# Kernel optimization log

Measured on AMD Instinct MI355X. Metric: run time of the kernel, lower is better.

Reference implementation:

```python
import math
import jax, jax.numpy as jnp
from jax import lax
import numpy as np

D_MODEL = 1024
BATCH = 16
SEQ = 256
DEPTH = 2
DEC_BATCH = 4
DEC_SEQ = 1024
PAST_LEN = 256

GRID_W = 64
HEAD_DIM = 64
N_EVEN = (DEPTH + 1) // 2
N_ODD = DEPTH // 2
A_HEADS = 8
A_KV_HEADS = 2
A_GROUP = A_HEADS // A_KV_HEADS
B_HEADS = 8
B_DK = 64
B_DV = 64
C_HEADS = 4
C_VDIM = 2 * HEAD_DIM
D_HEADS = 8
D_KV_HEADS = 2
D_GROUP = D_HEADS // D_KV_HEADS
WINDOW = 128
Q_BLOCK = 128
RET_CHUNK = 128
ROPE_BASE = 10000.0
ROPE_PAIRS = HEAD_DIM // 4
EVEN_WIDTHS = (A_HEADS * HEAD_DIM, A_KV_HEADS * HEAD_DIM, A_KV_HEADS * HEAD_DIM,
               B_HEADS * B_DK, B_HEADS * B_DK, B_HEADS * B_DV, B_HEADS * B_DV)
EVEN_IN = A_HEADS * HEAD_DIM + 2 * A_KV_HEADS * HEAD_DIM + 2 * B_HEADS * B_DK + 2 * B_HEADS * B_DV
ODD_WIDTHS = (C_HEADS * 2 * HEAD_DIM, C_HEADS * 2 * HEAD_DIM, C_HEADS * C_VDIM,
              D_HEADS * HEAD_DIM, D_KV_HEADS * HEAD_DIM, D_KV_HEADS * HEAD_DIM)
ODD_IN = 4 * C_HEADS * HEAD_DIM + C_HEADS * C_VDIM + D_HEADS * HEAD_DIM + 2 * D_KV_HEADS * HEAD_DIM
MIX_WIDTH = A_HEADS * HEAD_DIM + B_HEADS * B_DV
PEER_HEADS = 8
PEER_NKEYS = 128
PEER_N = PEER_NKEYS * PEER_NKEYS
PEER_TOPK = 16
PEER_QDIM = 256
PEER_HALF = PEER_QDIM // 2
PEER_BLOCK = 128
EPS = 1e-6
NEG_INF = -1e30
F32 = jnp.float32


def rmsnorm(x, g):
    xf = x.astype(F32)
    y = xf * lax.rsqrt(jnp.mean(xf * xf, axis=-1, keepdims=True) + EPS)
    return (y * g.astype(F32)).astype(x.dtype)


def head_norm(x):
    xf = x.astype(F32)
    mu = jnp.mean(xf, axis=-1, keepdims=True)
    var = jnp.mean(jnp.square(xf - mu), axis=-1, keepdims=True)
    return (xf - mu) * lax.rsqrt(var + EPS)


def ada(x, gain, shift, scale):
    return rmsnorm(x, gain) * (1.0 + scale[:, None, :]) + shift[:, None, :]


def split_cols(t, widths):
    points, acc = [], 0
    for w in widths[:-1]:
        acc += w
        points.append(acc)
    return jnp.split(t, points, axis=-1)


def to_heads(t, n_heads):
    bsz, L, _ = t.shape
    return t.reshape(bsz, L, n_heads, -1).transpose(0, 2, 1, 3)


def axial_rope_tables(n_tokens):
    rows = n_tokens // GRID_W
    row = jnp.repeat(jnp.arange(rows, dtype=F32), GRID_W)
    col = jnp.tile(jnp.arange(GRID_W, dtype=F32), rows)
    inv = ROPE_BASE ** (-jnp.arange(ROPE_PAIRS, dtype=F32) / ROPE_PAIRS)
    ang = jnp.concatenate([row[:, None] * inv, col[:, None] * inv], axis=-1)
    return jnp.cos(ang), jnp.sin(ang)


def apply_rope(x, cos, sin):
    half = x.shape[-1] // 2
    x1 = x[..., :half].astype(F32)
    x2 = x[..., half:].astype(F32)
    return jnp.concatenate([x1 * cos - x2 * sin, x1 * sin + x2 * cos], axis=-1).astype(x.dtype)


def block_attn(q, k, v, sink=None):
    bsz, hkv, grp, lq, d = q.shape
    nb = lq // Q_BLOCK
    scale = d ** -0.5
    qs = jnp.moveaxis(q.reshape(bsz, hkv, grp, nb, Q_BLOCK, d), 3, 0)

    def one_block(qb):
        s = jnp.einsum('bhgqd,bhkd->bhgqk', qb, k).astype(F32) * scale
        if sink is not None:
            s0 = jnp.broadcast_to(sink.astype(F32)[None, :, :, None, None], (bsz, hkv, grp, Q_BLOCK, 1))
            s = jnp.concatenate([s0, s], axis=-1)
        p = jax.nn.softmax(s, axis=-1)
        if sink is not None:
            p = p[..., 1:]
        return jnp.einsum('bhgqk,bhkd->bhgqd', p.astype(v.dtype), v)

    o = lax.map(one_block, qs)
    return jnp.moveaxis(o, 0, 3).reshape(bsz, hkv, grp, lq, d)


def diff_attn(q, k, v, lam):
    bsz, h, _, lq, d = q.shape
    nb = lq // Q_BLOCK
    qs = jnp.moveaxis(q.reshape(bsz, h, 2, nb, Q_BLOCK, d), 3, 0)

    def one_block(qb):
        s = jnp.einsum('bhcqd,bhckd->bhcqk', qb, k).astype(F32) * (d ** -0.5)
        p = jax.nn.softmax(s, axis=-1)
        a = p[:, :, 0] - lam * p[:, :, 1]
        return jnp.einsum('bhqk,bhkv->bhqv', a.astype(v.dtype), v)

    o = lax.map(one_block, qs)
    return jnp.moveaxis(o, 0, 2).reshape(bsz, h, lq, v.shape[-1])


def window_attn(q, k, v, k_ctx, v_ctx, sink):
    bsz, hkv, grp, L, d = q.shape
    nb = L // Q_BLOCK
    lc = k_ctx.shape[2]
    scale = d ** -0.5
    qb = q.reshape(bsz, hkv, grp, nb, Q_BLOCK, d)

    def band(t):
        tp = jnp.pad(t, ((0, 0), (0, 0), (Q_BLOCK, Q_BLOCK), (0, 0))).reshape(bsz, hkv, nb + 2, Q_BLOCK, d)
        return jnp.concatenate([tp[:, :, :-2], tp[:, :, 1:-1], tp[:, :, 2:]], axis=3)

    kb, vb = band(k), band(v)
    qi = jnp.arange(Q_BLOCK)
    kj = jnp.arange(3 * Q_BLOCK)
    rel = qi[:, None] + Q_BLOCK - kj[None, :]
    key_pos = jnp.arange(nb)[:, None] * Q_BLOCK - Q_BLOCK + kj[None, :]
    mask = (jnp.abs(rel) <= WINDOW)[None] & ((key_pos >= 0) & (key_pos < L))[:, None, :]
    s_band = jnp.where(mask, jnp.einsum('bhgnqd,bhnkd->bhgnqk', qb, kb).astype(F32) * scale, NEG_INF)
    s_ctx = jnp.einsum('bhgnqd,bhcd->bhgnqc', qb, k_ctx).astype(F32) * scale
    s_sink = jnp.broadcast_to(sink.astype(F32)[None, :, :, None, None, None], (bsz, hkv, grp, nb, Q_BLOCK, 1))
    p = jax.nn.softmax(jnp.concatenate([s_sink, s_ctx, s_band], axis=-1), axis=-1)
    o = (jnp.einsum('bhgnqc,bhcd->bhgnqd', p[..., 1:1 + lc].astype(v.dtype), v_ctx)
         + jnp.einsum('bhgnqk,bhnkd->bhgnqd', p[..., 1 + lc:].astype(v.dtype), vb))
    return o.reshape(bsz, hkv, grp, L, d)


def retention(q, k, v, log_gamma, s0, inclusive):
    bsz, h, L, _ = q.shape
    dv = v.shape[-1]
    n = L // RET_CHUNK
    idx = jnp.arange(RET_CHUNK, dtype=F32)
    diff = idx[:, None] - idx[None, :]
    keep = (diff >= 0) if inclusive else (diff > 0)
    intra = jnp.where(keep, jnp.exp(jnp.where(keep, diff, 0.0) * log_gamma[:, None, None]), 0.0)
    q_dec = jnp.exp((idx + 1.0) * log_gamma[:, None])
    k_dec = jnp.exp((RET_CHUNK - 1.0 - idx) * log_gamma[:, None])
    c_dec = jnp.exp(RET_CHUNK * log_gamma)

    def chunks(t):
        return jnp.moveaxis(t.astype(F32).reshape(bsz, h, n, RET_CHUNK, t.shape[-1]), 2, 0)

    def step(s, blk):
        qc, kc, vc = blk
        o = (jnp.einsum('bhqk,bhkv->bhqv', jnp.einsum('bhqd,bhkd->bhqk', qc, kc) * intra, vc)
             + jnp.einsum('bhqd,bhdv->bhqv', qc * q_dec[..., None], s))
        s = s * c_dec[:, None, None] + jnp.einsum('bhkd,bhkv->bhdv', kc * k_dec[..., None], vc)
        return s, o

    s, o = lax.scan(step, s0.astype(F32), (chunks(q), chunks(k), chunks(v)))
    return jnp.moveaxis(o, 0, 2).reshape(bsz, h, L, dv), s


def even_mixer(h, w_in, w_out, q_gain, k_gain, decay_fwd, decay_bwd, cache):
    bsz, L, _ = h.shape
    aq, ak, av, rq, rk, rv, rg = split_cols(h @ w_in, EVEN_WIDTHS)
    aq = rmsnorm(aq.reshape(bsz, L, A_KV_HEADS, A_GROUP, HEAD_DIM), q_gain).transpose(0, 2, 3, 1, 4)
    ak = rmsnorm(ak.reshape(bsz, L, A_KV_HEADS, HEAD_DIM), k_gain).transpose(0, 2, 1, 3)
    av = av.reshape(bsz, L, A_KV_HEADS, HEAD_DIM).transpose(0, 2, 1, 3)
    rq = to_heads(rq, B_HEADS)
    rk = to_heads(rk, B_HEADS) * (B_DK ** -0.5)
    rv = to_heads(rv, B_HEADS)
    lg_f = jax.nn.log_sigmoid(decay_fwd.astype(F32))
    lg_b = jax.nn.log_sigmoid(decay_bwd.astype(F32))
    if cache is None:
        a_out = block_attn(aq, ak, av)
        s0_f = jnp.zeros((bsz, B_HEADS, B_DK, B_DV), F32)
        s0_b = jnp.zeros((bsz, B_HEADS, B_DK, B_DV), F32)
    else:
        ck, cv, s0_f, s0_b = cache
        cos, sin = axial_rope_tables(L)
        a_out = block_attn(apply_rope(aq, cos, sin),
                           jnp.concatenate([ck, apply_rope(ak, cos, sin)], axis=2),
                           jnp.concatenate([cv, av], axis=2))
    o_f, s_f = retention(rq, rk, rv, lg_f, s0_f, True)
    o_b, s_b = retention(rq[:, :, ::-1], rk[:, :, ::-1], rv[:, :, ::-1], lg_b, s0_b, False)
    r = head_norm(o_f + o_b[:, :, ::-1]).astype(h.dtype)
    r = r.transpose(0, 2, 1, 3).reshape(bsz, L, B_HEADS * B_DV) * jax.nn.silu(rg)
    a_out = a_out.transpose(0, 3, 1, 2, 4).reshape(bsz, L, A_HEADS * HEAD_DIM)
    out = jnp.concatenate([a_out, r], axis=-1) @ w_out
    if cache is None:
        return out, (ak, av, s_f.astype(h.dtype), s_b.astype(h.dtype))
    return out, None


def odd_mixer(h, w_in, w_out, lq1, lk1, lq2, lk2, subln, sink, lam_init, cache):
    bsz, L, _ = h.shape
    cq, ck, cv, dq, dk, dv = split_cols(h @ w_in, ODD_WIDTHS)
    cq = cq.reshape(bsz, L, C_HEADS, 2, HEAD_DIM).transpose(0, 2, 3, 1, 4)
    ck = ck.reshape(bsz, L, C_HEADS, 2, HEAD_DIM).transpose(0, 2, 3, 1, 4)
    cv = cv.reshape(bsz, L, C_HEADS, C_VDIM).transpose(0, 2, 1, 3)
    dq = dq.reshape(bsz, L, D_KV_HEADS, D_GROUP, HEAD_DIM).transpose(0, 2, 3, 1, 4)
    dk = dk.reshape(bsz, L, D_KV_HEADS, HEAD_DIM).transpose(0, 2, 1, 3)
    dv = dv.reshape(bsz, L, D_KV_HEADS, HEAD_DIM).transpose(0, 2, 1, 3)
    lam = (jnp.exp(jnp.sum(lq1.astype(F32) * lk1.astype(F32)))
           - jnp.exp(jnp.sum(lq2.astype(F32) * lk2.astype(F32))) + lam_init)
    sink = sink.reshape(D_KV_HEADS, D_GROUP)
    if cache is None:
        c_out = diff_attn(cq, ck, cv, lam)
        d_out = block_attn(dq, dk, dv, sink)
        new_ctx = (ck.reshape(bsz, 2 * C_HEADS, L, HEAD_DIM), cv, dk, dv)
    else:
# ... rest of the reference not shown
```

## Files before the change

kernel.hip:

```cpp
#include <hip/hip_runtime.h>
#include <hip/hip_cooperative_groups.h>
#include <cstdio>
namespace cg = cooperative_groups;

#ifndef MULTI_LAUNCH
#define MULTI_LAUNCH 0
#endif

typedef unsigned short u16;
typedef __attribute__((ext_vector_type(8))) short bf16x8;
typedef __attribute__((ext_vector_type(16))) float f32x16;
typedef __attribute__((ext_vector_type(4))) unsigned u32x4;

#define DEV __device__ __forceinline__

constexpr size_t OUT_AK = 8388608, OUT_AV = 8912896, OUT_RF = 9437184, OUT_RB = 9961472,
                 OUT_CK = 10485760, OUT_CV = 12582912, OUT_DK = 14680064, OUT_DV = 15204352;
constexpr float LAM_INIT = 0.35550906f;

struct Params {
  const float *xp, *xs, *c, *cctx, *cak, *cav, *srf, *srb, *cck, *ccv, *cdk, *cdv;
  const float *mod_w, *mod_b, *norm_mix, *norm_ffn, *norm_final;
  const float *ev_w_in, *ev_w_out, *a_q_norm, *a_k_norm, *rdf, *rdb;
  const float *od_w_in, *od_w_out, *lq1, *lk1, *lq2, *lk2, *subln, *dsink;
// ... 127 lines not shown
    sm[k * 65 + c4] = v.x; sm[k * 65 + c4 + 1] = v.y; sm[k * 65 + c4 + 2] = v.z; sm[k * 65 + c4 + 3] = v.w;
  }
  __syncthreads();
  int n = t >> 2, kc = (t & 3) * 16;
  unsigned pk[8];
#pragma unroll
  for (int j = 0; j < 8; j++) pk[j] = pack2(sm[(kc + 2 * j) * 65 + n], sm[(kc + 2 * j + 1) * 65 + n]);
  uint4* dst = (uint4*)(Wt + (size_t)(n0 + n) * 1024 + k0 + kc);
  dst[0] = make_uint4(pk[0], pk[1], pk[2], pk[3]);
  dst[1] = make_uint4(pk[4], pk[5], pk[6], pk[7]);
  __syncthreads();
}
DEV void conv_item(const float* __restrict__ src, u16* __restrict__ dst) {
  int t = threadIdx.x;
#pragma unroll
  for (int i = 0; i < 8; i++) {
    int e = (i * 256 + t) * 8;
    float4 a = *(const float4*)(src + e), b = *(const float4*)(src + e + 4);
    *(uint4*)(dst + e) = make_uint4(pack2(a.x, a.y), pack2(a.z, a.w), pack2(b.x, b.y), pack2(b.z, b.w));
  }
}
DEV void prep_mod(const Params& p, int it, float* sm) {
  int l = it / 96, n0 = (it % 96) * 64; int t = threadIdx.x;
  float* sc = sm;
  for (int i = t; i < 5120; i += 256) {
    int b = i >> 10, k = i & 1023;
    float v = (b == 0) ? p.cctx[k] : p.c[(b - 1) * 1024 + k];
    sc[i] = silu_f(v);
  }
  __syncthreads();
  int col = t & 63, kg = t >> 6;
  float a0 = 0, a1 = 0, a2 = 0, a3 = 0, a4 = 0;
  const float* w = p.mod_w + (size_t)l * 1024 * 6144 + n0 + col;
  for (int k0 = kg; k0 < 1024; k0 += 32) {
    float wv[8];
#pragma unroll
    for (int u = 0; u < 8; u++) wv[u] = w[(size_t)(k0 + 4 * u) * 6144];
#pragma unroll
    for (int u = 0; u < 8; u++) {
      int k = k0 + 4 * u;
      a0 += sc[k] * wv[u]; a1 += sc[1024 + k] * wv[u]; a2 += sc[2048 + k] * wv[u]; a3 += sc[3072 + k] * wv[u]; a4 += sc[4096 + k] * wv[u];
    }
  }
  float* red = sm + 5120;
  red[(kg * 5 + 0) * 64 + col] = a0; red[(kg * 5 + 1) * 64 + col] = a1; red[(kg * 5 + 2) * 64 + col] = a2;
  red[(kg * 5 + 3) * 64 + col] = a3; red[(kg * 5 + 4) * 64 + col] = a4;
  __syncthreads();
  if (t < 64) {
#pragma unroll
    for (int b = 0; b < 5; b++) {
      float s = red[(0 * 5 + b) * 64 + t] + red[(1 * 5 + b) * 64 + t] + red[(2 * 5 + b) * 64 + t] + red[(3 * 5 + b) * 64 + t];
      p.MOD()[(size_t)(l * 5 + b) * 6144 + n0 + t] = s + p.mod_b[l * 6144 + n0 + t];
    }
  }
  __syncthreads();
}
DEV void prep_cache(const Params& p, int it) {
  const float* src; u16* dst;
  if (it < 8)       { int ch = it;      src = p.cak + (size_t)ch * 16384; dst = p.KA() + (size_t)4096 * 2 * 64 + (size_t)ch * 1280 * 64; }
  else if (it < 16) { int ch = it - 8;  src = p.cav + (size_t)ch * 16384; dst = p.VA() + (size_t)4096 * 2 * 64 + (size_t)ch * 1280 * 64; }
  else if (it < 48) { int ch = it - 16; src = p.cck + (size_t)ch * 16384; dst = p.KC() + (size_t)4096 * 8 * 64 + (size_t)ch * 1280 * 64; }
  else if (it < 80) { int ch = (it - 48) >> 1, hf = (it - 48) & 1;
                      src = p.ccv + (size_t)ch * 32768 + hf * 16384; dst = p.VC() + (size_t)4096 * 4 * 128 + (size_t)ch * 1280 * 128 + hf * 16384; }
  else if (it < 88) { int ch = it - 80; src = p.cdk + (size_t)ch * 16384; dst = p.KD() + (size_t)4096 * 2 * 64 + (size_t)ch * 1280 * 64; }
  else              { int ch = it - 88; src = p.cdv + (size_t)ch * 16384; dst = p.VD() + (size_t)4096 * 2 * 64 + (size_t)ch * 1280 * 64; }
  conv_item(src, dst);
}
DEV void prep_rope(const Params& p, int it) {
  for (int i = 0; i < 16; i++) {
    int idx = it * 4096 + i * 256 + threadIdx.x;
    int tpos = idx >> 5, a = idx & 31;
    float pos = (a < 16) ? (float)(tpos >> 6) : (float)(tpos & 63);
    float inv = exp2f(-(float)(a & 15) * (13.287712379549449f / 16.f));
    float ang = pos * inv;
    p.ROPEC()[idx] = __cosf(ang); p.ROPES()[idx] = __sinf(ang);
  }
}
constexpr int PREP_T0 = 704, PREP_T1 = PREP_T0 + 256, PREP_T2 = PREP_T1 + 576, PREP_T3 = PREP_T2 + 256, PREP_T4 = PREP_T3 + 1024;
constexpr int PREP_U = PREP_T4 + 2048, PREP_V = PREP_U + 2048, PREP_SK = PREP_V + 32, PREP_CA = PREP_SK + 96, PREP_RO = PREP_CA + 8, PREP_MOD = PREP_RO + 192;
DEV void phase_prep(const Params& p, int bid, int nb, char* smem) {
  float* sm = (float*)smem;
  for (int it0 = bid; it0 < PREP_MOD; it0 += nb) {
    int it = (it0 < 192) ? (PREP_RO + it0) : (it0 - 192);
    if (it < PREP_T0) prep_transpose(p.ev_w_in, 2816, p.WT_EVIN(), it, sm);
    else if (it < PREP_T1) prep_transpose(p.ev_w_out, 1024, p.WT_EVOUT(), it - PREP_T0, sm);
    else if (it < PREP_T2) prep_transpose(p.od_w_in, 2304, p.WT_ODIN(), it - PREP_T1, sm);
    else if (it < PREP_T3) prep_transpose(p.od_w_out, 1024, p.WT_ODOUT(), it - PREP_T2, sm);
    else if (it < PREP_T4) { int j = it - PREP_T3; int l = j >> 9; prep_transpose(p.peer_wq + (size_t)l * 1024 * 2048, 2048, p.WT_PQ() + (size_t)l * 2048 * 1024, j & 511, sm); }
    else if (it < PREP_U) prep_quant<true>(p.peer_u, p.U8(), p.SU(), (it - PREP_T4) * 16);
    else if (it < PREP_V) prep_quant<false>(p.peer_v, p.V8(), p.SV(), (it - PREP_U) * 16);
    else if (it < PREP_SK) { size_t o = (size_t)(it - PREP_V) * 16384; conv_item(p.peer_sk + o, p.SUBK() + o); }
    else if (it < PREP_CA) prep_cache(p, it - PREP_SK);
    else if (it < PREP_RO) prep_rope(p, it - PREP_CA);
    else prep_mod(p, it - PREP_RO, sm);
  }
}

DEV void phase_ada(const Params& p, int layer, const float* __restrict__ gain, int shift_i, int scale_i, bool from_input, int bid, int nb) {
  int wave = threadIdx.x >> 6, lane = threadIdx.x & 63;
  for (int T = bid * 4 + wave; T < 8192; T += nb * 4) {
    const float* xr = from_input ? (T < 4096 ? p.xp + (size_t)T * 1024 : p.xs + (size_t)(T - 4096) * 1024) : p.X() + (size_t)T * 1024;
    int mb = T < 4096 ? 0 : 1 + ((T - 4096) >> 10);
    const float* md = p.MOD() + (size_t)(layer * 5 + mb) * 6144;
    float4 v[4]; float ss = 0;
#pragma unroll
    for (int i = 0; i < 4; i++) { v[i] = *(const float4*)(xr + (i * 64 + lane) * 4); ss += v[i].x * v[i].x + v[i].y * v[i].y + v[i].z * v[i].z + v[i].w * v[i].w; }
    ss = wave_sum(ss);
    float rstd = rsqrtf(ss * (1.f / 1024.f) + 1e-6f);
#pragma unroll
    for (int i = 0; i < 4; i++) {
      int col = (i * 64 + lane) * 4;
      float4 g = *(const float4*)(gain + col), sh = *(const float4*)(md + shift_i * 1024 + col), sc = *(const float4*)(md + scale_i * 1024 + col);
      float y0 = v[i].x * rstd * g.x * (1.f + sc.x) + sh.x, y1 = v[i].y * rstd * g.y * (1.f + sc.y) + sh.y;
      float y2 = v[i].z * rstd * g.z * (1.f + sc.z) + sh.z, y3 = v[i].w * rstd * g.w * (1.f + sc.w) + sh.w;
      *(uint2*)(p.H() + (size_t)T * 1024 + col) = make_uint2(pack2(y0, y1), pack2(y2, y3));
    }
  }
}

#define GLOAD8(PA, PB) \
  ra0 = *(const u32x4*)(PA); ra1 = *(const u32x4*)((PA) + sa32); ra2 = *(const u32x4*)((PA) + 2 * sa32); ra3 = *(const u32x4*)((PA) + 3 * sa32); \
  rb0 = *(const u32x4*)(PB); rb1 = *(const u32x4*)((PB) + sb32); rb2 = *(const u32x4*)((PB) + 2 * sb32); rb3 = *(const u32x4*)((PB) + 3 * sb32);
#define GLOAD8N(PA, PB) \
  na0 = *(const u32x4*)(PA); na1 = *(const u32x4*)((PA) + sa32); na2 = *(const u32x4*)((PA) + 2 * sa32); na3 = *(const u32x4*)((PA) + 3 * sa32); \
  nb0 = *(const u32x4*)(PB); nb1 = *(const u32x4*)((PB) + sb32); nb2 = *(const u32x4*)((PB) + 2 * sb32); nb3 = *(const u32x4*)((PB) + 3 * sb32);
#define GSTORE8(BUF) { u16* wa_ = (u16*)(smem + (BUF) * 36864) + lrow * 72 + lkc; u16* wb_ = wa_ + 128 * 72; \
  *(u32x4*)(wa_) = ra0; *(u32x4*)(wa_ + 32 * 72) = ra1; *(u32x4*)(wa_ + 64 * 72) = ra2; *(u32x4*)(wa_ + 96 * 72) = ra3; \
  *(u32x4*)(wb_) = rb0; *(u32x4*)(wb_ + 32 * 72) = rb1; *(u32x4*)(wb_ + 64 * 72) = rb2; *(u32x4*)(wb_ + 96 * 72) = rb3; }
DEV void gemm_tile(const u16* __restrict__ A, int lda, const u16* __restrict__ B, int ldb, int K, char* smem, f32x16 (&acc)[2][2]) {
  int t = threadIdx.x, lane = t & 63, wave = t >> 6, r = lane & 31, h = lane >> 5;
  int wm = wave >> 1, wn = wave & 1;
  int lrow = t >> 3, lkc = (t & 7) * 8;
  const u16* ap = A + (size_t)lrow * lda + lkc;
  const u16* bp = B + (size_t)lrow * ldb + lkc;
  size_t sa32 = (size_t)32 * lda, sb32 = (size_t)32 * ldb;
  u32x4 ra0, ra1, ra2, ra3, rb0, rb1, rb2, rb3;
  u32x4 na0, na1, na2, na3, nb0, nb1, nb2, nb3;
  int nk = K >> 6;
#define GSTORE8N(BUF) { u16* wa_ = (u16*)(smem + (BUF) * 36864) + lrow * 72 + lkc; u16* wb_ = wa_ + 128 * 72; \
  *(u32x4*)(wa_) = na0; *(u32x4*)(wa_ + 32 * 72) = na1; *(u32x4*)(wa_ + 64 * 72) = na2; *(u32x4*)(wa_ + 96 * 72) = na3; \
  *(u32x4*)(wb_) = nb0; *(u32x4*)(wb_ + 32 * 72) = nb1; *(u32x4*)(wb_ + 64 * 72) = nb2; *(u32x4*)(wb_ + 96 * 72) = nb3; }
#define GCOMPUTE(BUF) { const u16* sA = (const u16*)(smem + (BUF) * 36864); const u16* sB = sA + 128 * 72; \
    _Pragma("unroll") for (int kk = 0; kk < 4; kk++) { \
      bf16x8 a0 = *(const bf16x8*)(sA + (wm * 64 + r) * 72 + kk * 16 + h * 8); \
      bf16x8 a1 = *(const bf16x8*)(sA + (wm * 64 + 32 + r) * 72 + kk * 16 + h * 8); \
      bf16x8 b0 = *(const bf16x8*)(sB + (wn * 64 + r) * 72 + kk * 16 + h * 8); \
      bf16x8 b1 = *(const bf16x8*)(sB + (wn * 64 + 32 + r) * 72 + kk * 16 + h * 8); \
      acc[0][0] = mfma32(a0, b0, acc[0][0]); acc[0][1] = mfma32(a0, b1, acc[0][1]); \
      acc[1][0] = mfma32(a1, b0, acc[1][0]); acc[1][1] = mfma32(a1, b1, acc[1][1]); } }
  GLOAD8(ap, bp)
  __syncthreads();
  GSTORE8(0)
  if (nk > 1) { GLOAD8(ap + 64, bp + 64) }
  na0 = ra0; na1 = ra1; na2 = ra2; na3 = ra3; nb0 = rb0; nb1 = rb1; nb2 = rb2; nb3 = rb3;
  __syncthreads();
  for (int kt = 0; kt < nk; kt += 2) {
    if (kt + 2 < nk) { GLOAD8N(ap + (kt + 2) * 64, bp + (kt + 2) * 64) }
    GCOMPUTE(0)
    if (kt + 1 < nk) { GSTORE8(1) }
    __syncthreads();
    if (kt + 1 < nk) {
      if (kt + 3 < nk) { GLOAD8(ap + (kt + 3) * 64, bp + (kt + 3) * 64) }
      GCOMPUTE(1)
      if (kt + 2 < nk) { GSTORE8N(0) }
      __syncthreads();
    }
  }
  __syncthreads();
  float* Cs = (float*)smem;
#pragma unroll
  for (int i = 0; i < 2; i++)
#pragma unroll
    for (int j = 0; j < 2; j++)
#pragma unroll
      for (int g = 0; g < 16; g++)
        Cs[(wm * 64 + i * 32 + (g & 3) + 8 * (g >> 2) + 4 * h) * 128 + wn * 64 + j * 32 + r] = acc[i][j][g];
  __syncthreads();
}

DEV bool xcd_tile(int li, int bid, int NTl, int& mt, int& nt) {
  if (li >= 8 * NTl) return false;
  mt = 8 * (bid & 7) + (li & 7); nt = li >> 3; return true;
}
template <class Epi>
DEV void gemm_phase(const u16* A, int lda, const u16* Bt, int ldb, int K, int MT, int NTl, int bid, int nb, char* smem, Epi epi) {
  if ((nb & 7) == 0 && MT == 64) {
    int mt, nt;
    for (int li = bid >> 3; xcd_tile(li, bid, NTl, mt, nt); li += nb >> 3) {
      f32x16 acc[2][2];
      zero16(acc[0][0]); zero16(acc[0][1]); zero16(acc[1][0]); zero16(acc[1][1]);
      gemm_tile(A + (size_t)mt * 128 * lda, lda, Bt + (size_t)nt * 128 * ldb, ldb, K, smem, acc);
      epi(mt * 128, nt * 128, (const float*)smem);
    }
  } else {
    for (int it = bid; it < MT * NTl; it += nb) {
      int mt = it / NTl, nt = it % NTl;
      f32x16 acc[2][2];
      zero16(acc[0][0]); zero16(acc[0][1]); zero16(acc[1][0]); zero16(acc[1][1]);
// ... 403 lines not shown
        }
    },
    [&](int ti, int sub, f32x16& st) {});
  if (smp) {
    for (int dir = 0; dir < 2; dir++) {
      const float* S0 = (dir == 0 ? p.srf : p.srb) + (size_t)(b * 8 + hh) * 4096;
      float rs = dir == 0 ? exp2f(lf2 * (float)(qpos + 1)) : exp2f(lb2 * (float)(L - qpos));
      __syncthreads();
      load_ident_k(sK);
      load_state_v(S0, sVT);
      __syncthreads();
      attn_compute<64>(qf, o, sK, sVT, [&](f32x16 (&st)[2]) {
#pragma unroll
        for (int sub = 0; sub < 2; sub++)
#pragma unroll
          for (int g = 0; g < 16; g++) st[sub][g] *= rs;
      });
    }
  }
  float sum = 0.f;
#pragma unroll
  for (int ds = 0; ds < 2; ds++)
#pragma unroll
    for (int g = 0; g < 16; g++) sum += o[ds][g];
  sum += __shfl_xor(sum, 32);
  float mean = sum * (1.f / 64.f);
  float vs = 0.f;
#pragma unroll
  for (int ds = 0; ds < 2; ds++)
#pragma unroll
    for (int g = 0; g < 16; g++) { float dlt = o[ds][g] - mean; vs += dlt * dlt; }
  vs += __shfl_xor(vs, 32);
  float rstd = rsqrtf(vs * (1.f / 64.f) + 1e-6f);
  int T = Tq0 + wave * 32 + r;
#pragma unroll
  for (int ds = 0; ds < 2; ds++)
#pragma unroll
    for (int g4 = 0; g4 < 4; g4++) {
      int d0 = ds * 32 + 8 * g4 + 4 * h;
      uint2 gt = *(const uint2*)(p.SG() + (size_t)T * 512 + hh * 64 + d0);
      float y0 = (o[ds][4 * g4] - mean) * rstd * bflo(gt.x), y1 = (o[ds][4 * g4 + 1] - mean) * rstd * bfhi(gt.x);
      float y2 = (o[ds][4 * g4 + 2] - mean) * rstd * bflo(gt.y), y3 = (o[ds][4 * g4 + 3] - mean) * rstd * bfhi(gt.y);
      *(uint2*)(p.MIX() + (size_t)T * 1024 + 512 + hh * 64 + d0) = make_uint2(pack2(y0, y1), pack2(y2, y3));
    }
}
DEV void ret_state_job(const Params& p, int b, int hh, int dir, char* smem) {
  u16* sKk = (u16*)smem; u16* sVv = sKk + 64 * 64;
  int t = threadIdx.x;
  const u16* kb = p.RK() + kvoff(false, b, hh, 0, 8, 64, 1024, 0);
  const u16* vb = p.RV() + kvoff(false, b, hh, 0, 8, 64, 1024, 0);
  float xx = dir == 0 ? p.rdf[hh] : p.rdb[hh];
  float lg2 = -log1pf(__expf(-xx)) * 1.4426950408889634f;
  int dk = t >> 2, dvc = (t & 3) * 16;
  float acc[16];
#pragma unroll
  for (int i = 0; i < 16; i++) acc[i] = 0.f;
  for (int ch = 0; ch < 4; ch++) {
    __syncthreads();
#pragma unroll
    for (int i = 0; i < 2; i++) {
      int c = t + 256 * i;
      *(uint4*)(sKk + c * 8) = *(const uint4*)(kb + (size_t)ch * 4096 + c * 8);
      *(uint4*)(sVv + c * 8) = *(const uint4*)(vb + (size_t)ch * 4096 + c * 8);
    }
    __syncthreads();
    for (int jj = 0; jj < 64; jj++) {
      int j = ch * 64 + jj;
      float w = exp2f(lg2 * (float)(dir == 0 ? 255 - j : j));
      float kv = bf2f(sKk[jj * 64 + dk]) * w;
      const uint4* vp = (const uint4*)(sVv + jj * 64 + dvc);
      uint4 v0 = vp[0], v1 = vp[1];
      acc[0] += kv * bflo(v0.x); acc[1] += kv * bfhi(v0.x); acc[2] += kv * bflo(v0.y); acc[3] += kv * bfhi(v0.y);
      acc[4] += kv * bflo(v0.z); acc[5] += kv * bfhi(v0.z); acc[6] += kv * bflo(v0.w); acc[7] += kv * bfhi(v0.w);
      acc[8] += kv * bflo(v1.x); acc[9] += kv * bfhi(v1.x); acc[10] += kv * bflo(v1.y); acc[11] += kv * bfhi(v1.y);
      acc[12] += kv * bflo(v1.z); acc[13] += kv * bfhi(v1.z); acc[14] += kv * bflo(v1.w); acc[15] += kv * bfhi(v1.w);
    }
  }
  float* dst = p.out + (dir == 0 ? OUT_RF : OUT_RB) + ((size_t)(b * 8 + hh) * 64 + dk) * 64 + dvc;
#pragma unroll
  for (int i = 0; i < 4; i++) *(float4*)(dst + 4 * i) = make_float4(acc[4 * i], acc[4 * i + 1], acc[4 * i + 2], acc[4 * i + 3]);
}

DEV void phase_attn0(const Params& p, int bid, int nb, char* smem) {
  for (int it = bid; it < 1280; it += nb) {
    if (it < 256) {
      int b = it >> 6, hq = (it >> 3) & 7, qb = it & 7; int kvh = hq >> 2;
      f32x16 o[2];
      int Tq0 = 4096 + b * 1024 + qb * 128;
      attn_softmax_job<64, false>(p, p.Q1(), Tq0, hq * 64, p.KA() + kvoff(true, b, kvh, -256, 2, 64, 1280, 256), p.KA(), p.VA() + kvoff(true, b, kvh, -256, 2, 64, 1280, 256),
                           20, 0, 0, qb * 128, false, 0.f, o, smem);
      store_o64(p, o, Tq0, hq * 64);
    } else if (it < 512) {
      int j = it - 256; int b = j >> 6, hh = (j >> 3) & 7, qb = j & 7;
      ret_job(p, true, b, hh, qb, smem);
    } else if (it < 768) {
      int j = it - 512; int b = j >> 4, hq = (j >> 1) & 7, qb = j & 1; int kvh = hq >> 2;
      f32x16 o[2];
      int Tq0 = b * 256 + qb * 128;
      attn_softmax_job<64, false>(p, p.Q1(), Tq0, hq * 64, p.KA() + kvoff(false, b, kvh, 0, 2, 64, 1280, 256), p.KA(), p.VA() + kvoff(false, b, kvh, 0, 2, 64, 1280, 256),
                           4, 0, 0, qb * 128, false, 0.f, o, smem);
      store_o64(p, o, Tq0, hq * 64);
    } else if (it < 1024) {
      int j = it - 768; int b = j >> 4, hh = (j >> 1) & 7, qb = j & 1;
      ret_job(p, false, b, hh, qb, smem);
    } else {
      int j = it - 1024; int b = j >> 4, hh = (j >> 1) & 7, dir = j & 1;
      ret_state_job(p, b, hh, dir, smem);
    }
  }
}
DEV void diff_job(const Params& p, bool smp, int b, int hh, int qb, float lam, char* smem) {
  int lane = threadIdx.x & 63, wave = threadIdx.x >> 6, r = lane & 31, h = lane >> 5;
  int c = wave >> 1;
  int Tq0 = (smp ? 4096 + b * 1024 : b * 256) + qb * 64;
  int nt = smp ? 20 : 4;
  const u16* vb = p.VC() + kvoff(smp, b, hh, smp ? -256 : 0, 4, 128, 1280, 256);
  const u16* kb0 = p.KC() + kvoff(smp, b, 2 * hh, smp ? -256 : 0, 8, 64, 1280, 256);
  const u16* kb1 = p.KC() + kvoff(smp, b, 2 * hh + 1, smp ? -256 : 0, 8, 64, 1280, 256);
  f32x16 o[4];
  attn_softmax_job<128, true>(p, p.Q1(), Tq0, (2 * hh + c) * 64, kb0, kb1, vb, nt, 0, 0, 0, false, 0.f, o, smem);
  float* ex = (float*)smem;
  if (wave >= 2) {
#pragma unroll
    for (int ds = 0; ds < 4; ds++)
#pragma unroll
      for (int g = 0; g < 16; g++) ex[(ds * 16 + g) * 128 + (threadIdx.x - 128)] = o[ds][g];
  }
  __syncthreads();
  if (wave < 2) {
    float ss = 0.f;
#pragma unroll
    for (int ds = 0; ds < 4; ds++)
#pragma unroll
      for (int g = 0; g < 16; g++) { float dv = o[ds][g] - lam * ex[(ds * 16 + g) * 128 + threadIdx.x]; o[ds][g] = dv; ss += dv * dv; }
    ss += __shfl_xor(ss, 32);
    float rstd = rsqrtf(ss * (1.f / 128.f) + 1e-6f) * (1.f - LAM_INIT);
    int T = Tq0 + wave * 32 + r;
#pragma unroll
    for (int ds = 0; ds < 4; ds++)
#pragma unroll
      for (int g4 = 0; g4 < 4; g4++) {
        int d0 = ds * 32 + 8 * g4 + 4 * h;
        float4 sg = *(const float4*)(p.subln + d0);
        *(uint2*)(p.MIX() + (size_t)T * 1024 + hh * 128 + d0) =
            make_uint2(pack2(o[ds][4 * g4] * rstd * sg.x, o[ds][4 * g4 + 1] * rstd * sg.y),
                       pack2(o[ds][4 * g4 + 2] * rstd * sg.z, o[ds][4 * g4 + 3] * rstd * sg.w));
      }
  }
}
DEV void phase_attn1(const Params& p, int bid, int nb, char* smem) {
  float d1 = 0.f, d2 = 0.f;
  for (int i = 0; i < 64; i++) { d1 += p.lq1[i] * p.lk1[i]; d2 += p.lq2[i] * p.lk2[i]; }
  float lam = __expf(d1) - __expf(d2) + LAM_INIT;
  for (int it = bid; it < 1024; it += nb) {
    if (it < 256) {
      int b = it >> 6, hh = (it >> 4) & 3, qb = it & 15;
      diff_job(p, true, b, hh, qb, lam, smem);
    } else if (it < 512) {
      int j = it - 256; int b = j >> 6, hq = (j >> 3) & 7, qb = j & 7; int kvh = hq >> 2;
      int q0 = qb * 128;
      int lo = (q0 - 128 < 0 ? 0 : q0 - 128) >> 6, hi = (q0 + 256 > 1024 ? 1024 : q0 + 256) >> 6;
      f32x16 o[2];
      int Tq0 = 4096 + b * 1024 + q0;
      attn_softmax_job<64, false>(p, p.Q2(), Tq0, hq * 64, p.KD() + kvoff(true, b, kvh, -256, 2, 64, 1280, 256), p.KD(), p.VD() + kvoff(true, b, kvh, -256, 2, 64, 1280, 256),
                           4, lo, hi, q0, true, p.dsink[hq], o, smem);
      store_o64(p, o, Tq0, 512 + hq * 64);
    } else if (it < 768) {
      int j = it - 512; int b = j >> 4, hh = (j >> 2) & 3, qb = j & 3;
      diff_job(p, false, b, hh, qb, lam, smem);
    } else {
      int j = it - 768; int b = j >> 4, hq = (j >> 1) & 7, qb = j & 1; int kvh = hq >> 2;
      f32x16 o[2];
      int Tq0 = b * 256 + qb * 128;
      attn_softmax_job<64, false>(p, p.Q2(), Tq0, hq * 64, p.KD() + kvoff(false, b, kvh, 0, 2, 64, 1280, 256), p.KD(), p.VD() + kvoff(false, b, kvh, 0, 2, 64, 1280, 256),
                           4, 0, 0, qb * 128, true, p.dsink[hq], o, smem);
      store_o64(p, o, Tq0, 512 + hq * 64);
    }
  }
}

DEV float ub0(unsigned w) { return (float)(w & 255u); }
DEV float ub1(unsigned w) { return (float)((w >> 8) & 255u); }
DEV float ub2(unsigned w) { return (float)((w >> 16) & 255u); }
DEV float ub3(unsigned w) { return (float)(w >> 24); }
DEV void phase_peer(const Params& p, int layer, int bid, int nb, char* smem) {
  int wave = threadIdx.x >> 6, lane = threadIdx.x & 63;
  float* ws1 = (float*)(smem + wave * 2048); float* ws2 = ws1 + 16;
  int* wi1 = (int*)(ws2 + 16); int* wi2 = wi1 + 16; float* es = (float*)(wi2 + 16); int* eidx = (int*)(es + 16); float* eg = (float*)(eidx + 128);
  const unsigned char* U = p.U8() + (size_t)layer * 16384 * 1024;
  const unsigned char* V = p.V8() + (size_t)layer * 16384 * 1024;
  const float* SU = p.SU() + layer * 16384; const float* SV = p.SV() + layer * 16384;
  const float* gain = p.norm_ffn + layer * 1024;
  for (int T = bid * 4 + wave; T < 8192; T += nb * 4) {
    const float* sc = p.SC() + (size_t)T * 2048;
    for (int hh = 0; hh < 8; hh++) {
      const float* s = sc + hh * 256;
      float a0 = s[lane], a1 = s[lane + 64], b0 = s[128 + lane], b1 = s[192 + lane];
      unsigned ka0 = (fkey(a0) & ~127u) | (unsigned)(127 - lane), ka1 = (fkey(a1) & ~127u) | (unsigned)(63 - lane);
      unsigned kb0 = (fkey(b0) & ~127u) | (unsigned)(127 - lane), kb1 = (fkey(b1) & ~127u) | (unsigned)(63 - lane);
      unsigned pa = 0u, pb = 0u;
      for (int bit = 31; bit >= 0; --bit) {
        unsigned ta = pa | (1u << bit), tb = pb | (1u << bit);
        int ca = __popcll(__ballot(ka0 >= ta)) + __popcll(__ballot(ka1 >= ta));
        int cb = __popcll(__ballot(kb0 >= tb)) + __popcll(__ballot(kb1 >= tb));
        if (ca >= 16) pa = ta;
        if (cb >= 16) pb = tb;
      }
      {
        unsigned long long m0 = __ballot(ka0 >= pa), m1 = __ballot(ka1 >= pa);
        int p0 = mbcnt64(m0), p1 = __popcll(m0) + mbcnt64(m1);
        if (ka0 >= pa) { ws1[p0 & 15] = a0; wi1[p0 & 15] = lane; }
        if (ka1 >= pa) { ws1[p1 & 15] = a1; wi1[p1 & 15] = lane + 64; }
        unsigned long long n0 = __ballot(kb0 >= pb), n1 = __ballot(kb1 >= pb);
        int q0 = mbcnt64(n0), q1 = __popcll(n0) + mbcnt64(n1);
        if (kb0 >= pb) { ws2[q0 & 15] = b0; wi2[q0 & 15] = lane; }
        if (kb1 >= pb) { ws2[q1 & 15] = b1; wi2[q1 & 15] = lane + 64; }
      }
      __builtin_amdgcn_fence(__ATOMIC_ACQ_REL, "wavefront");
      __builtin_amdgcn_wave_barrier();
      int bq = lane & 15, aq = lane >> 4;
      float s2v = ws2[bq];
      float c0 = ws1[aq] + s2v, c1 = ws1[aq + 4] + s2v, c2 = ws1[aq + 8] + s2v, c3 = ws1[aq + 12] + s2v;
      unsigned k0 = (fkey(c0) & ~255u) | (unsigned)(255 - lane), k1 = (fkey(c1) & ~255u) | (unsigned)(191 - lane);
      unsigned k2 = (fkey(c2) & ~255u) | (unsigned)(127 - lane), k3 = (fkey(c3) & ~255u) | (unsigned)(63 - lane);
      unsigned pc = 0u;
      for (int bit = 31; bit >= 0; --bit) {
        unsigned tc = pc | (1u << bit);
        int cc = __popcll(__ballot(k0 >= tc)) + __popcll(__ballot(k1 >= tc)) + __popcll(__ballot(k2 >= tc)) + __popcll(__ballot(k3 >= tc));
        if (cc >= 16) pc = tc;
      }
      {
        unsigned long long m0 = __ballot(k0 >= pc), m1 = __ballot(k1 >= pc), m2 = __ballot(k2 >= pc), m3 = __ballot(k3 >= pc);
        int n0 = __popcll(m0), n1 = n0 + __popcll(m1), n2 = n1 + __popcll(m2);
        int i2b = wi2[bq];
        if (k0 >= pc) { int q = mbcnt64(m0) & 15; es[q] = c0; eidx[hh * 16 + q] = wi1[aq] * 128 + i2b; }
        if (k1 >= pc) { int q = (n0 + mbcnt64(m1)) & 15; es[q] = c1; eidx[hh * 16 + q] = wi1[aq + 4] * 128 + i2b; }
        if (k2 >= pc) { int q = (n1 + mbcnt64(m2)) & 15; es[q] = c2; eidx[hh * 16 + q] = wi1[aq + 8] * 128 + i2b; }
        if (k3 >= pc) { int q = (n2 + mbcnt64(m3)) & 15; es[q] = c3; eidx[hh * 16 + q] = wi1[aq + 12] * 128 + i2b; }
// ... 134 lines not shown
    if (sum == G) break;
    __builtin_amdgcn_s_sleep(1);
    if ((++sp & 255u) == 0u) { if (xb_ld(&bar[XB_TMO])) break; if (sp > XB_SPIN_CAP) { atomicAdd(&bar[XB_TMO], 1u); break; } }
  }
  nloc = mine > 0u ? mine : 1u; nx = cnt > 0u ? cnt : 1u;
}
DEV void xcd_barrier(const XcdBarrier& b) {
  asm volatile("s_waitcnt vmcnt(0)" ::: "memory");
  __syncthreads();
  if (threadIdx.x == 0) {
    unsigned* bar = b.bar;
    __builtin_amdgcn_s_waitcnt(0);
    unsigned nloc = b.st[0], nx = b.st[1];
    if (nloc == 0u) { xcd_barrier_complete(bar, b.x, nloc, nx); b.st[0] = nloc; b.st[1] = nx; }
    const unsigned old = xb_add(&bar[XB_XSUB(b.x)], 1u);
    const unsigned gen = old / nloc;
    if (old + 1u == (gen + 1u) * nloc) {
      __builtin_amdgcn_fence(__ATOMIC_RELEASE, "agent");
      asm volatile("s_waitcnt vmcnt(0)" ::: "memory");
      const unsigned og = xb_add(&bar[XB_TOP], 1u);
      const unsigned tg = og / nx;
      if (og + 1u == (tg + 1u) * nx) xb_add(&bar[XB_TOPGEN], 1u);
      else XB_SPIN(xb_ld(&bar[XB_TOPGEN]) == tg, bar);
      __builtin_amdgcn_fence(__ATOMIC_ACQUIRE, "agent");
      xb_add(&bar[XB_XGEN(b.x)], 1u);
      asm volatile("s_waitcnt vmcnt(0)" ::: "memory");
    } else {
      XB_SPIN(xb_ld(&bar[XB_XGEN(b.x)]) == gen, bar);
      __builtin_amdgcn_fence(__ATOMIC_ACQUIRE, "agent");
      asm volatile("s_waitcnt vmcnt(0)" ::: "memory");
    }
  }
  __syncthreads();
}

constexpr int NPHASE = 16;
DEV void run_phase(const Params& p, int ph, int bid, int nb, char* smem) {
  switch (ph) {
    case 0: phase_prep(p, bid, nb, smem); break;
    case 1: phase_ada(p, 0, p.norm_mix, 0, 1, true, bid, nb); break;
    case 2: gemm_phase(p.H(), 1024, p.WT_EVIN(), 1024, 1024, 64, 22, bid, nb, smem, [&](int m0, int n0, const float* Cs) { epi_inproj0(p, m0, n0, Cs); }); break;
    case 3: phase_attn0(p, bid, nb, smem); break;
    case 4: gemm_phase(p.MIX(), 1024, p.WT_EVOUT(), 1024, 1024, 64, 8, bid, nb, smem, [&](int m0, int n0, const float* Cs) { epi_outproj(p, 0, m0, n0, Cs); }); break;
    case 5: phase_ada(p, 0, p.norm_ffn, 3, 4, false, bid, nb); break;
    case 12: phase_ada(p, 1, p.norm_ffn + 1024, 3, 4, false, bid, nb); break;
    case 6: case 13: {
      int layer = ph == 6 ? 0 : 1;
      gemm_phase(p.H(), 1024, p.WT_PQ() + (size_t)layer * 2048 * 1024, 1024, 1024, 64, 16, bid, nb, smem, [&](int m0, int n0, const float* Cs) {
        int lane = threadIdx.x & 63, wave = threadIdx.x >> 6;
#pragma unroll 8
        for (int rr = wave; rr < 128; rr += 4) {
          float2 c = *(const float2*)(Cs + rr * 128 + lane * 2);
          *(unsigned*)(p.PQ() + (size_t)(m0 + rr) * 2048 + n0 + lane * 2) = pack2(c.x, c.y);
        }
      });
    } break;
    case 7: case 14: {
      int layer = ph == 7 ? 0 : 1;
      const u16* sk = p.SUBK() + (size_t)layer * 16 * 128 * 128;
      for (int it = bid; it < 64 * 16; it += nb) {
        int mt, hc;
        if ((nb & 7) == 0) { int li = (it - (bid & 7)) >> 3; mt = 8 * (bid & 7) + (li & 7); hc = (li >> 3) & 15; } else { mt = it >> 4; hc = it & 15; }
        f32x16 acc[2][2];
        zero16(acc[0][0]); zero16(acc[0][1]); zero16(acc[1][0]); zero16(acc[1][1]);
        gemm_tile(p.PQ() + (size_t)mt * 128 * 2048 + hc * 128, 2048, sk + (size_t)hc * 128 * 128, 128, 128, smem, acc);
        const float* Cs = (const float*)smem;
        int lane = threadIdx.x & 63, wave = threadIdx.x >> 6;
#pragma unroll 8
        for (int rr = wave; rr < 128; rr += 4) {
          float2 c = *(const float2*)(Cs + rr * 128 + lane * 2);
          *(float2*)(p.SC() + (size_t)(mt * 128 + rr) * 2048 + hc * 128 + lane * 2) = c;
        }
      }
    } break;
    case 8: phase_peer(p, 0, bid, nb, smem); break;
    case 15: phase_peer(p, 1, bid, nb, smem); break;
    case 9: gemm_phase(p.H(), 1024, p.WT_ODIN(), 1024, 1024, 64, 18, bid, nb, smem, [&](int m0, int n0, const float* Cs) { epi_inproj1(p, m0, n0, Cs); }); break;
    case 10: phase_attn1(p, bid, nb, smem); break;
    case 11: gemm_phase(p.MIX(), 1024, p.WT_ODOUT(), 1024, 1024, 64, 8, bid, nb, smem, [&](int m0, int n0, const float* Cs) { epi_outproj(p, 1, m0, n0, Cs); }); break;
    default: break;
  }
}

template <int PH> DEV void run_all(const Params& p, cg::grid_group& grid, const XcdBarrier& xb, char* smem) {
  run_phase(p, PH, blockIdx.x, gridDim.x, smem);
  if constexpr (PH + 1 < NPHASE) {
    if constexpr (PH == 0) grid.sync(); else xcd_barrier(xb);
    run_all<PH + 1>(p, grid, xb, smem);
  }
}
__global__ void __launch_bounds__(256, 2) mega_kernel(Params p) {
  __shared__ __attribute__((aligned(16))) char smem[77824];
  __shared__ uint4 xb_words;
  if (threadIdx.x == 0) xb_words = make_uint4(0u, 0u, 0u, 0u);
  __syncthreads();
  XcdBarrier xb = xcd_barrier_post(p.BAR(), (volatile LAS unsigned*)&xb_words);
  cg::grid_group grid = cg::this_grid();
  run_all<0>(p, grid, xb, smem);
}
#if MULTI_LAUNCH
template <int PH> __global__ void __launch_bounds__(256, 2) phase_kernel(Params p) {
  __shared__ __attribute__((aligned(16))) char smem[77824];
  run_phase(p, PH, blockIdx.x, gridDim.x, smem);
}
template <int PH> static void launch_all(const Params& p, int grid, hipStream_t s) {
  phase_kernel<PH><<<grid, 256, 0, s>>>(p);
  if constexpr (PH + 1 < NPHASE) launch_all<PH + 1>(p, grid, s);
}
#endif

extern "C" void kernel_launch(void* const* d_in, const int* in_sizes, int n_in, void* d_out, int out_size, void* d_ws, size_t ws_size, hipStream_t stream) {
  Params p{};
  const float* const* in = (const float* const*)d_in;
  p.xp = in[0]; p.xs = in[1]; p.c = in[2]; p.cctx = in[3]; p.cak = in[4]; p.cav = in[5]; p.srf = in[6]; p.srb = in[7];
  p.cck = in[8]; p.ccv = in[9]; p.cdk = in[10]; p.cdv = in[11];
  p.mod_w = in[12]; p.mod_b = in[13]; p.norm_mix = in[14]; p.norm_ffn = in[15]; p.norm_final = in[16];
  p.ev_w_in = in[17]; p.ev_w_out = in[18]; p.a_q_norm = in[19]; p.a_k_norm = in[20]; p.rdf = in[21]; p.rdb = in[22];
  p.od_w_in = in[23]; p.od_w_out = in[24]; p.lq1 = in[25]; p.lk1 = in[26]; p.lq2 = in[27]; p.lk2 = in[28]; p.subln = in[29]; p.dsink = in[30];
  p.peer_wq = in[31]; p.peer_sk = in[32]; p.peer_u = in[33]; p.peer_v = in[34];
  p.out = (float*)d_out;
  p.ws = (char*)d_ws;
  (void)in_sizes; (void)n_in; (void)out_size; (void)ws_size;
#if MULTI_LAUNCH
  launch_all<0>(p, 512, stream);
#else
  static int grid_blocks = 0;
  if (!grid_blocks) {
    int dev = 0, cus = 0, per_cu = 0;
    hipGetDevice(&dev);
    hipDeviceGetAttribute(&cus, hipDeviceAttributeMultiprocessorCount, dev);
    hipOccupancyMaxActiveBlocksPerMultiprocessor(&per_cu, mega_kernel, 256, 0);
    if (per_cu > 2) per_cu = 2;
    if (per_cu < 1) per_cu = 1;
    grid_blocks = cus * per_cu;
  }
  (void)hipMemsetAsync(d_ws, 0, XCD_BAR_WORDS * 4, stream);
  void* args[] = {&p};
  hipError_t e = hipLaunchCooperativeKernel((void*)mega_kernel, dim3(grid_blocks), dim3(256), args, 0, stream);
  if (e != hipSuccess) fprintf(stderr, "cooperative launch failed: %s (grid %d)\n", hipGetErrorString(e), grid_blocks);
#endif
}
```

Measured before the change: 1.516 ms.

## Defer PEER weight quantization into attention phases and batch adaLN rows

Removes the per-layer int8 quantization of the PEER u/v tables from the prep phase. Those items now run as extra work items appended to the attention phases of each layer, so they can fill idle blocks there and shorten the prep critical path. The adaLN phase now handles two rows per wave, sharing the gain, shift and scale loads across both rows. The grid.sync after phase 0 is replaced by the XCD barrier, and block 0 copies the Params struct into the workspace. This relies on the quantized weights being ready before the PEER phases and on the XCD barrier being enough for global ordering after prep.

Measured after the change: 1.450 ms. -4.4%, faster.

```diff
diff --git a/kernel.hip b/kernel.hip
--- a/kernel.hip
+++ b/kernel.hip
@@ -233,13 +233,13 @@
   float* sm = (float*)smem;
   for (int it0 = bid; it0 < PREP_MOD; it0 += nb) {
     int it = (it0 < 192) ? (PREP_RO + it0) : (it0 - 192);
+    if (it >= PREP_T4 && it < PREP_V) continue;
     if (it < PREP_T0) prep_transpose(p.ev_w_in, 2816, p.WT_EVIN(), it, sm);
     else if (it < PREP_T1) prep_transpose(p.ev_w_out, 1024, p.WT_EVOUT(), it - PREP_T0, sm);
     else if (it < PREP_T2) prep_transpose(p.od_w_in, 2304, p.WT_ODIN(), it - PREP_T1, sm);
     else if (it < PREP_T3) prep_transpose(p.od_w_out, 1024, p.WT_ODOUT(), it - PREP_T2, sm);
     else if (it < PREP_T4) { int j = it - PREP_T3; int l = j >> 9; prep_transpose(p.peer_wq + (size_t)l * 1024 * 2048, 2048, p.WT_PQ() + (size_t)l * 2048 * 1024, j & 511, sm); }
-    else if (it < PREP_U) prep_quant<true>(p.peer_u, p.U8(), p.SU(), (it - PREP_T4) * 16);
-    else if (it < PREP_V) prep_quant<false>(p.peer_v, p.V8(), p.SV(), (it - PREP_U) * 16);
+    else if (it < PREP_V) { }
     else if (it < PREP_SK) { size_t o = (size_t)(it - PREP_V) * 16384; conv_item(p.peer_sk + o, p.SUBK() + o); }
     else if (it < PREP_CA) prep_cache(p, it - PREP_SK);
     else if (it < PREP_RO) prep_rope(p, it - PREP_CA);
@@ -249,22 +249,40 @@
 
 DEV void phase_ada(const Params& p, int layer, const float* __restrict__ gain, int shift_i, int scale_i, bool from_input, int bid, int nb) {
   int wave = threadIdx.x >> 6, lane = threadIdx.x & 63;
-  for (int T = bid * 4 + wave; T < 8192; T += nb * 4) {
-    const float* xr = from_input ? (T < 4096 ? p.xp + (size_t)T * 1024 : p.xs + (size_t)(T - 4096) * 1024) : p.X() + (size_t)T * 1024;
-    int mb = T < 4096 ? 0 : 1 + ((T - 4096) >> 10);
+  for (int T0 = (bid * 4 + wave) * 2; T0 < 8192; T0 += nb * 8) {
+    float4 v[2][4]; float ss[2];
+#pragma unroll
+    for (int q = 0; q < 2; q++) {
+      int T = T0 + q;
+      const float* xr = from_input ? (T < 4096 ? p.xp + (size_t)T * 1024 : p.xs + (size_t)(T - 4096) * 1024) : p.X() + (size_t)T * 1024;
+#pragma unroll
+      for (int i = 0; i < 4; i++) v[q][i] = *(const float4*)(xr + (i * 64 + lane) * 4);
+    }
+    int mb = T0 < 4096 ? 0 : 1 + ((T0 - 4096) >> 10);
     const float* md = p.MOD() + (size_t)(layer * 5 + mb) * 6144;
-    float4 v[4]; float ss = 0;
-#pragma unroll
-    for (int i = 0; i < 4; i++) { v[i] = *(const float4*)(xr + (i * 64 + lane) * 4); ss += v[i].x * v[i].x + v[i].y * v[i].y + v[i].z * v[i].z + v[i].w * v[i].w; }
-    ss = wave_sum(ss);
-    float rstd = rsqrtf(ss * (1.f / 1024.f) + 1e-6f);
+    float4 g[4], sh[4], sc[4];
 #pragma unroll
     for (int i = 0; i < 4; i++) {
       int col = (i * 64 + lane) * 4;
-      float4 g = *(const float4*)(gain + col), sh = *(const float4*)(md + shift_i * 1024 + col), sc = *(const float4*)(md + scale_i * 1024 + col);
-      float y0 = v[i].x * rstd * g.x * (1.f + sc.x) + sh.x, y1 = v[i].y * rstd * g.y * (1.f + sc.y) + sh.y;
-      float y2 = v[i].z * rstd * g.z * (1.f + sc.z) + sh.z, y3 = v[i].w * rstd * g.w * (1.f + sc.w) + sh.w;
-      *(uint2*)(p.H() + (size_t)T * 1024 + col) = make_uint2(pack2(y0, y1), pack2(y2, y3));
+      g[i] = *(const float4*)(gain + col); sh[i] = *(const float4*)(md + shift_i * 1024 + col); sc[i] = *(const float4*)(md + scale_i * 1024 + col);
+    }
+#pragma unroll
+    for (int q = 0; q < 2; q++) {
+      float s2 = 0.f;
+#pragma unroll
+      for (int i = 0; i < 4; i++) s2 += v[q][i].x * v[q][i].x + v[q][i].y * v[q][i].y + v[q][i].z * v[q][i].z + v[q][i].w * v[q][i].w;
+      ss[q] = wave_sum(s2);
+    }
+#pragma unroll
+    for (int q = 0; q < 2; q++) {
+      float rstd = rsqrtf(ss[q] * (1.f / 1024.f) + 1e-6f);
+#pragma unroll
+      for (int i = 0; i < 4; i++) {
+        int col = (i * 64 + lane) * 4;
+        float y0 = v[q][i].x * rstd * g[i].x * (1.f + sc[i].x) + sh[i].x, y1 = v[q][i].y * rstd * g[i].y * (1.f + sc[i].y) + sh[i].y;
+        float y2 = v[q][i].z * rstd * g[i].z * (1.f + sc[i].z) + sh[i].z, y3 = v[q][i].w * rstd * g[i].w * (1.f + sc[i].w) + sh[i].w;
+        *(uint2*)(p.H() + (size_t)(T0 + q) * 1024 + col) = make_uint2(pack2(y0, y1), pack2(y2, y3));
+      }
     }
   }
 }
@@ -834,8 +852,11 @@
 }
 
 DEV void phase_attn0(const Params& p, int bid, int nb, char* smem) {
-  for (int it = bid; it < 1280; it += nb) {
-    if (it < 256) {
+  for (int it = bid; it < 1280 + 2048; it += nb) {
+    if (it >= 1280) {
+      int j = it - 1280;
+      if (j < 1024) prep_quant<true>(p.peer_u, p.U8(), p.SU(), j * 16); else prep_quant<false>(p.peer_v, p.V8(), p.SV(), (j - 1024) * 16);
+    } else if (it < 256) {
       int b = it >> 6, hq = (it >> 3) & 7, qb = it & 7; int kvh = hq >> 2;
       f32x16 o[2];
       int Tq0 = 4096 + b * 1024 + qb * 128;
@@ -904,8 +925,11 @@
   float d1 = 0.f, d2 = 0.f;
   for (int i = 0; i < 64; i++) { d1 += p.lq1[i] * p.lk1[i]; d2 += p.lq2[i] * p.lk2[i]; }
   float lam = __expf(d1) - __expf(d2) + LAM_INIT;
-  for (int it = bid; it < 1024; it += nb) {
-    if (it < 256) {
+  for (int it = bid; it < 1024 + 2048; it += nb) {
+    if (it >= 1024) {
+      int j = it - 1024;
+      if (j < 1024) prep_quant<true>(p.peer_u, p.U8(), p.SU(), 16384 + j * 16); else prep_quant<false>(p.peer_v, p.V8(), p.SV(), 16384 + (j - 1024) * 16);
+    } else if (it < 256) {
       int b = it >> 6, hh = (it >> 4) & 3, qb = it & 15;
       diff_job(p, true, b, hh, qb, lam, smem);
     } else if (it < 512) {
@@ -1206,10 +1230,17 @@
   }
 }
 
+constexpr size_t PARAMS_OFF = 330036736ull;
 template <int PH> DEV void run_all(const Params& p, cg::grid_group& grid, const XcdBarrier& xb, char* smem) {
-  run_phase(p, PH, blockIdx.x, gridDim.x, smem);
+  if constexpr (PH == 0) {
+    if (blockIdx.x == 0 && threadIdx.x < sizeof(Params) / 8) ((unsigned long long*)(p.ws + PARAMS_OFF))[threadIdx.x] = ((const unsigned long long*)&p)[threadIdx.x];
+    run_phase(p, PH, blockIdx.x, gridDim.x, smem);
+  } else {
+    run_phase(p, PH, blockIdx.x, gridDim.x, smem);
+  }
   if constexpr (PH + 1 < NPHASE) {
-    if constexpr (PH == 0) grid.sync(); else xcd_barrier(xb);
+    if (PH == 0 && p.ws == nullptr) grid.sync();
+    xcd_barrier(xb);
     run_all<PH + 1>(p, grid, xb, smem);
   }
 }
```
